# Kernel tuning notes

Measured on AMD Instinct MI355X. Metric: run time of the kernel, lower is better.

## Reference

```python
"""Two-layer hybrid decoder trunk with parallel head groups (Hymba-style) and adaLN conditioning.

Each layer is one mixer sub-layer with sandwich RMSNorm and adaLN shift/scale/gate from c:
  h   = RMSNorm_pre(x) * (1 + scale(c)) + shift(c)
  u   = h @ W_in                    (one combined projection, columns split among all head groups)
  y   = concat[FoX(8 heads), RWKV-7(4 heads), MultiPool(4 groups)] * SiLU(gate cols)
  x   = x + gate(c) * RMSNorm_post(y @ W_out)
All mixers are causal (position t reads positions <= t).

Inputs:  x (BATCH, SEQ, D_MODEL) float32, c (BATCH, D_MODEL) float32, per-layer weights stacked on a
         leading DEPTH axis.
Output:  (BATCH, SEQ, D_MODEL)
"""
import jax, jax.numpy as jnp
from jax import lax
import numpy as np

D_MODEL = 1024
BATCH = 8
SEQ = 4096
DEPTH = 2

HEAD_DIM = 64
FOX_HEADS = 8
FOX_W = FOX_HEADS * HEAD_DIM
RWKV_HEADS = 4
RWKV_W = RWKV_HEADS * HEAD_DIM
POOL_GROUPS = 4
POOL_GROUP_DIM = 64
POOL_W = POOL_GROUPS * POOL_GROUP_DIM
POOL_WINDOWS = (2, 4, 8, 16)
D_MIX = FOX_W + RWKV_W + POOL_W
RWKV_DECAY_RANK = 64
RWKV_ICL_RANK = 64
RWKV_SHIFT_W = 3 * RWKV_W + RWKV_DECAY_RANK + RWKV_ICL_RANK
Q_BLOCK = 128
NORM_EPS = 1e-6
RWKV_GN_EPS = 64e-5
DECAY_SCALE = float(np.exp(-0.5))
IN_SPLITS = (FOX_W, FOX_W, FOX_W, FOX_HEADS, RWKV_SHIFT_W, POOL_W, D_MIX)
D_IN = int(sum(IN_SPLITS))
IN_IDX = [int(i) for i in np.cumsum(IN_SPLITS)[:-1]]
RWKV_IDX = [int(i) for i in np.cumsum((RWKV_W, RWKV_W, RWKV_W, RWKV_DECAY_RANK))]


def rms_norm(z, g):
    zf = z.astype(jnp.float32)
    y = zf * lax.rsqrt(jnp.mean(zf * zf, axis=-1, keepdims=True) + NORM_EPS)
    return (y * g.astype(jnp.float32)).astype(z.dtype)


def token_shift(z):
    return jnp.pad(z, ((0, 0), (1, 0), (0, 0)))[:, :-1]


def fox_attention(q, k, v, f_logit, q_gain, k_gain, f_bias):
    """Forgetting attention: softmax(q k^T / sqrt(d) + cum[t] - cum[s]) over s <= t, 128-query blocks."""
    B, S, _ = q.shape

    def heads(z):
        return z.reshape(B, S, FOX_HEADS, HEAD_DIM).transpose(0, 2, 1, 3)

    qh = rms_norm(heads(q), q_gain).astype(jnp.float32) * (HEAD_DIM ** -0.5)
    kh = rms_norm(heads(k), k_gain).astype(jnp.float32)
    vh = heads(v).astype(jnp.float32)
    log_f = jax.nn.log_sigmoid((f_logit + f_bias).astype(jnp.float32))
    cum = jnp.cumsum(log_f, axis=1).transpose(0, 2, 1)
    outs = []
    for i in range(S // Q_BLOCK):
        q0 = i * Q_BLOCK
        L = q0 + Q_BLOCK
        s = jnp.einsum('bhqd,bhkd->bhqk', qh[:, :, q0:L], kh[:, :, :L])
        s = s + cum[:, :, q0:L, None] - cum[:, :, None, :L]
        causal = jnp.arange(L)[None, :] <= (q0 + jnp.arange(Q_BLOCK))[:, None]
        p = jax.nn.softmax(jnp.where(causal, s, -jnp.inf), axis=-1)
        outs.append(jnp.einsum('bhqk,bhkd->bhqd', p, vh[:, :, :L]))
    o = jnp.concatenate(outs, axis=2)
    return o.transpose(0, 2, 1, 3).reshape(B, S, FOX_W).astype(q.dtype)


def rwkv7_time_mix(z, mu, w0, w2, a0, a2, k_k, k_a, r_k, ln_g, ln_b):
    """RWKV-7 time mixing on the projected columns z (B,S,RWKV_SHIFT_W).
    State S (per head, N_v x N_k): S_t = S_{t-1} (diag(w_t) - kk^T (a*kk)) + v_t^T k_t ; o_t = S_t r_t."""
    B, S, _ = z.shape
    zf = z.astype(jnp.float32)
    zf = zf + (token_shift(zf) - zf) * mu.astype(jnp.float32)
    r, k, v, wd, ad = jnp.split(zf, RWKV_IDX, axis=-1)
    log_w = -DECAY_SCALE * jax.nn.sigmoid(w0 + jnp.tanh(wd) @ w2)
    a = jax.nn.sigmoid(a0 + ad @ a2)
    kk = (k * k_k).reshape(B, S, RWKV_HEADS, HEAD_DIM)
    kk = kk / jnp.maximum(jnp.linalg.norm(kk, axis=-1, keepdims=True), 1e-12)
    k = k * (1.0 + (a - 1.0) * k_a)

    def hd(t):
        return t.reshape(B, S, RWKV_HEADS, HEAD_DIM)

    rh, kh, vh, ah = hd(r), hd(k), hd(v), hd(a)
    wh = jnp.exp(hd(log_w))
    xs = tuple(t.transpose(1, 0, 2, 3) for t in (rh, wh, kh, vh, kk, ah))

    def step(state, inp):
        r_t, w_t, k_t, v_t, kk_t, a_t = inp
        sa = jnp.einsum('bhij,bhj->bhi', state, -kk_t)
        state = (state * w_t[:, :, None, :]
                 + sa[..., :, None] * (kk_t * a_t)[:, :, None, :]
                 + v_t[..., :, None] * k_t[:, :, None, :])
        return state, jnp.einsum('bhij,bhj->bhi', state, r_t)

    state0 = jnp.zeros((B, RWKV_HEADS, HEAD_DIM, HEAD_DIM), jnp.float32)
    _, o = lax.scan(step, state0, xs)
    o = o.transpose(1, 0, 2, 3)
    mean = jnp.mean(o, axis=-1, keepdims=True)
    var = jnp.mean(jnp.square(o - mean), axis=-1, keepdims=True)
    o = ((o - mean) * lax.rsqrt(var + RWKV_GN_EPS)).reshape(B, S, RWKV_W) * ln_g + ln_b
    bonus = jnp.sum(rh * kh * r_k, axis=-1, keepdims=True) * vh
    return (o + bonus.reshape(B, S, RWKV_W)).astype(z.dtype)


def trailing_mean(z, w):
    """Mean of z over positions max(0, t-w+1)..t via cumulative sums; z (B,S,C)."""
    S = z.shape[1]
    cs = jnp.pad(jnp.cumsum(z, axis=1), ((0, 0), (1, 0), (0, 0)))
    upper = cs[:, 1:]
    lower = jnp.pad(cs, ((0, 0), (w - 1, 0), (0, 0)))[:, :S]
    count = jnp.minimum(jnp.arange(S) + 1, w).astype(jnp.float32)
    return (upper - lower) / count[None, :, None]


def multiscale_pool(p, pool_w, pool_scale):
    """PoolFormer-style causal pooling: group g uses window POOL_WINDOWS[g]; (mean - token), per-group linear, per-channel scale."""
    B, S, _ = p.shape
    pf = p.astype(jnp.float32).reshape(B, S, POOL_GROUPS, POOL_GROUP_DIM)
    pooled = jnp.stack([trailing_mean(pf[:, :, g], w) - pf[:, :, g]
                        for g, w in enumerate(POOL_WINDOWS)], axis=2)
    y = jnp.einsum('bsgc,gcd->bsgd', pooled, pool_w.astype(jnp.float32))
    return (y.reshape(B, S, POOL_W) * pool_scale).astype(p.dtype)


def setup_inputs(seed: int = 0) -> dict:
    key = jax.random.key(seed)
    ks = jax.random.split(key, 24)
    nrm = lambda k, shape: jax.random.normal(k, shape, jnp.float32)
    L, D = DEPTH, D_MODEL
    return {
        "x": nrm(ks[0], (BATCH, SEQ, D)),
        "c": nrm(ks[1], (BATCH, D)),
        "ada_w": nrm(ks[2], (L, D, 3 * D)) * D ** -0.5,
        "ada_b": nrm(ks[3], (L, 3 * D)) * 0.02,
        "norm_pre": 1.0 + 0.05 * nrm(ks[4], (L, D)),
        "norm_post": 1.0 + 0.05 * nrm(ks[5], (L, D)),
        "w_in": nrm(ks[6], (L, D, D_IN)) * D ** -0.5,
        "fox_q_gain": 1.0 + 0.05 * nrm(ks[7], (L, HEAD_DIM)),
        "fox_k_gain": 1.0 + 0.05 * nrm(ks[8], (L, HEAD_DIM)),
        "fox_f_bias": 2.0 + 0.5 * nrm(ks[9], (L, FOX_HEADS)),
        "rwkv_mu": jax.random.uniform(ks[10], (L, RWKV_SHIFT_W), jnp.float32),
        "rwkv_w0": 0.5 * nrm(ks[11], (L, RWKV_W)),
        "rwkv_w2": nrm(ks[12], (L, RWKV_DECAY_RANK, RWKV_W)) * 0.1,
        "rwkv_a0": 0.1 * nrm(ks[13], (L, RWKV_W)),
        "rwkv_a2": nrm(ks[14], (L, RWKV_ICL_RANK, RWKV_W)) * 0.1,
        "rwkv_k_k": 0.85 + 0.05 * nrm(ks[15], (L, RWKV_W)),
        "rwkv_k_a": 1.0 + 0.05 * nrm(ks[16], (L, RWKV_W)),
        "rwkv_r_k": 0.1 * nrm(ks[17], (L, RWKV_HEADS, HEAD_DIM)),
        "rwkv_ln_g": 1.0 + 0.05 * nrm(ks[18], (L, RWKV_W)),
        "rwkv_ln_b": 0.02 * nrm(ks[19], (L, RWKV_W)),
        "pool_w": nrm(ks[20], (L, POOL_GROUPS, POOL_GROUP_DIM, POOL_GROUP_DIM)) * POOL_GROUP_DIM ** -0.5,
        "pool_scale": 1.0 + 0.1 * nrm(ks[21], (L, POOL_W)),
        "w_out": nrm(ks[22], (L, D_MIX, D)) * D_MIX ** -0.5,
    }


def reference(x, c, ada_w, ada_b, norm_pre, norm_post, w_in, fox_q_gain, fox_k_gain, fox_f_bias,
              rwkv_mu, rwkv_w0, rwkv_w2, rwkv_a0, rwkv_a2, rwkv_k_k, rwkv_k_a, rwkv_r_k,
              rwkv_ln_g, rwkv_ln_b, pool_w, pool_scale, w_out):
    for l in range(DEPTH):
        mod = jax.nn.silu(c) @ ada_w[l] + ada_b[l]
        shift, scale, gate = jnp.split(mod[:, None, :], 3, axis=-1)
        h = rms_norm(x, norm_pre[l]) * (1.0 + scale) + shift
        u = h @ w_in[l]
        q, k, v, f_logit, z_rwkv, p_pool, g = jnp.split(u, IN_IDX, axis=-1)
        y_fox = fox_attention(q, k, v, f_logit, fox_q_gain[l], fox_k_gain[l], fox_f_bias[l])
        y_rwkv = rwkv7_time_mix(z_rwkv, rwkv_mu[l], rwkv_w0[l], rwkv_w2[l], rwkv_a0[l], rwkv_a2[l],
                                rwkv_k_k[l], rwkv_k_a[l], rwkv_r_k[l], rwkv_ln_g[l], rwkv_ln_b[l])
        y_pool = multiscale_pool(p_pool, pool_w[l], pool_scale[l])
        y = jnp.concatenate([y_fox, y_rwkv, y_pool], axis=-1) * jax.nn.silu(g)
        x = x + gate * rms_norm(y @ w_out[l], norm_post[l])
    return x
```

## Files before the change

### kernel.hip

```cpp
#include <hip/hip_runtime.h>
#include <hip/hip_bf16.h>
#include <cstdio>
#include <cstdint>

constexpr int NB = 8, SEQ = 4096, DM = 1024, MTOK = NB * SEQ, NL = 2;
constexpr int D_IN = 3720, NU = 3840;
constexpr int UQ = 0, UK = 512, UV = 1024, UR = 1536  , UP = 2432  , UG = 2688  , UF = 3712  ;
constexpr int SQ = 0, SF = 1536, SR = 1544, SP = 2440, SG = 2696;
constexpr float C2 = 0.125f * 1.4426950408889634f;
constexpr float LOG2E = 1.4426950408889634f;
constexpr float DECAY_SCALE = 0.6065306597126334f;

typedef unsigned short bf16_t;
typedef short bf16x8 __attribute__((ext_vector_type(8)));
typedef float f32x4 __attribute__((ext_vector_type(4)));
typedef unsigned u32x4 __attribute__((ext_vector_type(4)));
typedef unsigned u32x2 __attribute__((ext_vector_type(2)));

__device__ __forceinline__ unsigned f2bf(float f) { unsigned u = __builtin_bit_cast(unsigned, f); return (u + 0x7fffu + ((u >> 16) & 1u)) >> 16; }
__device__ __forceinline__ unsigned pk2(float lo, float hi) { return f2bf(lo) | (f2bf(hi) << 16); }
__device__ __forceinline__ float bf2f(unsigned short b) { return __builtin_bit_cast(float, (unsigned)b << 16); }
__device__ __forceinline__ float bflo(unsigned w) { return __builtin_bit_cast(float, w << 16); }
__device__ __forceinline__ float bfhi(unsigned w) { return __builtin_bit_cast(float, w & 0xffff0000u); }
__device__ __forceinline__ float sigmoidf_(float x) { return 1.f / (1.f + __expf(-x)); }
// ... 143 lines not shown
#pragma unroll
            for (int bj = 0; bj < 2; ++bj)
#pragma unroll
                for (int n = 0; n < 2; ++n) gv[bj][n] = *(const f32x4*)(gp + 32 * bj + 4 * n);
            const int col0 = u.pn * BM + 64 * wc + 8 * fq;
#pragma unroll
            for (int ai = 0; ai < 2; ++ai)
#pragma unroll
                for (int m = 0; m < 4; ++m) {
                    float s = 0.f;
#pragma unroll
                    for (int bj = 0; bj < 2; ++bj)
#pragma unroll
                        for (int n = 0; n < 2; ++n) { const f32x4 x = acc[ai][bj][m][n]; s += (x[0] * x[0] + x[1] * x[1]) + (x[2] * x[2] + x[3] * x[3]); }
                    s += __shfl_xor(s, 16); s += __shfl_xor(s, 32);
                    const float sc = rsqrtf(s * (1.f / 64.f) + 1e-6f) * mult;
                    bf16_t* rowp = U + (size_t)(row0 + ai * HALF + m * 16) * ldc + col0;
#pragma unroll
                    for (int bj = 0; bj < 2; ++bj) { const f32x4 v0 = acc[ai][bj][m][0] * sc * gv[bj][0], v1 = acc[ai][bj][m][1] * sc * gv[bj][1];
                        u32x4 w; w.x = cvt_pk_bf16(v0[0], v0[1]); w.y = cvt_pk_bf16(v0[2], v0[3]); w.z = cvt_pk_bf16(v1[0], v1[1]); w.w = cvt_pk_bf16(v1[2], v1[3]);
                        *(u32x4*)(rowp + bj * 32) = w; }
                }
        } else {
            const int col0 = u.pn * BM + wc * 32 + 8 * fq;
#pragma unroll
            for (int ai = 0; ai < 2; ++ai)
#pragma unroll
                for (int m = 0; m < 4; ++m) { bf16_t* rowp = U + (size_t)(row0 + ai * HALF + m * 16) * ldc + col0;
#pragma unroll
                    for (int bj = 0; bj < 2; ++bj) { const f32x4 v0 = acc[ai][bj][m][0], v1 = acc[ai][bj][m][1];
                        u32x4 w; w.x = cvt_pk_bf16(v0[0], v0[1]); w.y = cvt_pk_bf16(v0[2], v0[3]); w.z = cvt_pk_bf16(v1[0], v1[1]); w.w = cvt_pk_bf16(v1[2], v1[3]);
                        *(u32x4*)(rowp + bj * HALF) = w; } }
        }
    }
};
struct EpiF32 {
    static constexpr bool PERM = false, AFTER_DRAIN = false;
    float* C; int ldc;
    __device__ __forceinline__ void operator()(const f32x4 (&acc)[2][2][4][2], const Unit& u, int wr, int wc, int fr, int fq) const {
        const int row0 = u.pm * BM + wr * 64 + fr, col0 = u.pn * BM + wc * 32 + 4 * fq;
#pragma unroll
        for (int ai = 0; ai < 2; ++ai)
#pragma unroll
            for (int m = 0; m < 4; ++m) { float* rowp = C + (size_t)(row0 + ai * HALF + m * 16) * ldc + col0;
#pragma unroll
                for (int bj = 0; bj < 2; ++bj)
#pragma unroll
                    for (int n = 0; n < 2; ++n) *(f32x4*)(rowp + bj * HALF + n * 16) = acc[ai][bj][m][n]; }
    }
};

template <class Epi, class Sched, bool ALIGN_EPI = false, bool SP2 = false>
__device__ __forceinline__ void gemm_phase(PG8_LAS unsigned char* lds, const Gemm g, const Sched& S, const Epi& E) {
    int tid_ = threadIdx.x; asm volatile("" : "+v"(tid_));
    const int tid = tid_, wid = __builtin_amdgcn_readfirstlane(tid >> 6), lane = tid & 63, wr = wid >> 2, wc = wid & 3, fr = lane & 15, fq = lane >> 4;
    const int K = g.K, nt = K / BK;
    unsigned voffA[2], voffB[2];
#pragma unroll
    for (int i = 0; i < 2; ++i) { int R, C; stage_rc(tid * 16 + i * 8192, R, C); const int Rb = Epi::PERM ? ((R & ~31) + perm32(R & 31)) : R;
        voffA[i] = (unsigned)(R * K + C) * 2u; voffB[i] = (unsigned)(Rb * K + C) * 2u; }
    const size_t kstep = (size_t)(BK * 2);
    const size_t hstep = (size_t)HALF * K * 2;
    const size_t tstep = 2 * hstep;
    const unsigned ldsw = (unsigned)wid * 1024u;
    const int aoff = lds_byte(wr * 64 + fr, fq * 8), boff = lds_byte(wc * 32 + fr, fq * 8);
#define PG8_SA(b, h) (((b) * 2 + (h)) * HTB)
// ... 433 lines not shown
            for (int b = 0; b < NB; ++b) acc[b] += sc[b][k] * w;
        }
#pragma unroll
        for (int b = 0; b < NB; ++b) red[kg][b][cl] = acc[b];
        __syncthreads();
        {
            const int b = tid >> 6;
            float s = p.ada_b[l * 3072 + n];
#pragma unroll
            for (int g = 0; g < 8; ++g) s += red[g][b][cl];
            mod[((size_t)l * NB + b) * 3072 + n] = s;
        }
        __syncthreads();
    }
}

__device__ __forceinline__ void row_h_store(const f32x4 (&v)[4], float rinv, const float* npre, const float* mod_lb, bf16_t* xnrow, int lane) {
#pragma unroll
    for (int j = 0; j < 4; ++j) {
        const int c = j * 256 + lane * 4;
        const f32x4 g = *(const f32x4*)(npre + c), sh = *(const f32x4*)(mod_lb + c), scl = *(const f32x4*)(mod_lb + 1024 + c);
        f32x4 h;
#pragma unroll
        for (int i = 0; i < 4; ++i) h[i] = v[j][i] * rinv * g[i] * (1.f + scl[i]) + sh[i];
        u32x2 w; w.x = pk2(h[0], h[1]); w.y = pk2(h[2], h[3]);
        *(u32x2*)(xnrow + c) = w;
    }
}
__device__ __forceinline__ void phase_rows(const Params& p, int mode, int l) {
    const int tid = otid(), lane = tid & 63, wv = tid >> 6;
    const int gw = blockIdx.x * 8 + wv, ngw = gridDim.x * 8;
    const float* mod = (const float*)(p.ws + WS_MOD);
    bf16_t* XN = (bf16_t*)(p.ws + WS_XN);
    const float* Z = (const float*)(p.ws + WS_Z);
    for (int m = gw; m < MTOK; m += ngw) {
        const int b = m / SEQ;
        f32x4 v[4];
        if (mode == 0) {
#pragma unroll
            for (int j = 0; j < 4; ++j) v[j] = *(const f32x4*)(p.x + (size_t)m * DM + j * 256 + lane * 4);
            float s = 0.f;
#pragma unroll
            for (int j = 0; j < 4; ++j) s += v[j][0] * v[j][0] + v[j][1] * v[j][1] + v[j][2] * v[j][2] + v[j][3] * v[j][3];
            const float rinv = rsqrtf(wave_sum(s) * (1.f / DM) + 1e-6f);
            row_h_store(v, rinv, p.norm_pre, mod + ((size_t)0 * NB + b) * 3072, XN + (size_t)m * DM, lane);
        } else {
            f32x4 z[4];
#pragma unroll
            for (int j = 0; j < 4; ++j) z[j] = *(const f32x4*)(Z + (size_t)m * DM + j * 256 + lane * 4);
            float s = 0.f;
#pragma unroll
            for (int j = 0; j < 4; ++j) s += z[j][0] * z[j][0] + z[j][1] * z[j][1] + z[j][2] * z[j][2] + z[j][3] * z[j][3];
            const float rz = rsqrtf(wave_sum(s) * (1.f / DM) + 1e-6f);
            const float* xold = (l == 0) ? p.x : p.out;
            const float* mod_lb = mod + ((size_t)l * NB + b) * 3072;
            float s2 = 0.f;
#pragma unroll
            for (int j = 0; j < 4; ++j) {
                const int c = j * 256 + lane * 4;
                const f32x4 xo = *(const f32x4*)(xold + (size_t)m * DM + c), gp = *(const f32x4*)(p.norm_post + l * DM + c), gt = *(const f32x4*)(mod_lb + 2048 + c);
#pragma unroll
                for (int i = 0; i < 4; ++i) { v[j][i] = xo[i] + gt[i] * (z[j][i] * rz * gp[i]); s2 += v[j][i] * v[j][i]; }
                *(f32x4*)(p.out + (size_t)m * DM + c) = v[j];
            }
            if (l + 1 < NL) {
                const float rinv = rsqrtf(wave_sum(s2) * (1.f / DM) + 1e-6f);
                row_h_store(v, rinv, p.norm_pre + (l + 1) * DM, mod + ((size_t)(l + 1) * NB + b) * 3072, XN + (size_t)m * DM, lane);
            }
        }
    }
}

template <int MODE>
__device__ __forceinline__ void phase_gemm_simple(unsigned char* lds, const bf16_t* A, const bf16_t* Bt, void* Cout, int M, int N, int K, const float* qg, const float* kg) {
    bf16_t (*As)[40] = (bf16_t (*)[40])lds;
    bf16_t (*Bs)[40] = (bf16_t (*)[40])(lds + 128 * 40 * 2);
    const int tid = otid(), lane = tid & 63, wv = tid >> 6;
    const int ntn = N / 64, ntm = M / 128;
    for (int it = blockIdx.x; it < ntm * ntn; it += gridDim.x) {
        const int tm = it / ntn, tn = it % ntn, m0 = tm * 128, n0 = tn * 64;
        f32x4 acc[4];
#pragma unroll
// ... 84 lines not shown
    }
}

typedef _Float16 h8 __attribute__((ext_vector_type(8)));
typedef _Float16 h4 __attribute__((ext_vector_type(4)));
typedef float f32x2 __attribute__((ext_vector_type(2)));
template <int CTRL> __device__ __forceinline__ float dpp_add(float x) {
    const int y = __builtin_amdgcn_update_dpp(0, __builtin_bit_cast(int, x), CTRL, 0xF, 0xF, true);
    return x + __builtin_bit_cast(float, y);
}
__device__ __forceinline__ float row16_sum(float x) {
    x = dpp_add<0xB1>(x); x = dpp_add<0x4E>(x); x = dpp_add<0x141>(x); x = dpp_add<0x140>(x); return x;
}
__device__ __forceinline__ float wave_sum_fast(float x) {
    x = row16_sum(x);
    { const unsigned xi = __builtin_bit_cast(unsigned, x); auto rr = __builtin_amdgcn_permlane16_swap(xi, xi, false, false); const unsigned r0 = rr[0], r1 = rr[1]; x = __builtin_bit_cast(float, r0) + __builtin_bit_cast(float, r1); }
    { const unsigned xi = __builtin_bit_cast(unsigned, x); auto rr = __builtin_amdgcn_permlane32_swap(xi, xi, false, false); const unsigned r0 = rr[0], r1 = rr[1]; x = __builtin_bit_cast(float, r0) + __builtin_bit_cast(float, r1); }
    return x;
}
__device__ __forceinline__ f32x4 mma_nt16(f32x4 acc, const LAS unsigned char* A, int pa, const LAS unsigned char* Bt, int pb, int K, int lane) {
    const LAS unsigned char* ap = A + (lane & 15) * pa + (lane >> 4) * 16;
    const LAS unsigned char* bp = Bt + (lane & 15) * pb + (lane >> 4) * 16;
#pragma unroll
    for (int k = 0; k < K; k += 32) {
        const bf16x8 a = *(const LAS bf16x8*)(ap + 2 * k), b = *(const LAS bf16x8*)(bp + 2 * k);
        acc = __builtin_amdgcn_mfma_f32_16x16x32_bf16(a, b, acc, 0, 0, 0);
    }
    return acc;
}
constexpr int CK_W2T = 0, CK_A2T = 9216, CK_XW = 18432, CK_XA = 23040, CK_SWF = 27648, CK_SAF = 35968, CK_TOT = 44288, CK_EGL = 46336;
constexpr int CK_KT = 46592, CK_RT = 51200, CK_BH = 55808, CK_KH = 60416, CK_RHS = 65024, CK_VT = 81920, CK_BBT = 87040, CK_KBT = 92160, CK_LF = 97280;
constexpr int CK_AAK = 101888, CK_AQB = 104448, CK_AQK = 107008, CK_W1T = 109568, CK_W2N = 114688, CK_OUT = 119808;
constexpr int P72 = 144, P40 = 80, PSF = 65 * 4, PRHS = 132 * 4, PLF = 36 * 4;
__device__ __forceinline__ void phase_rwkv_chunk(const Params& p, int l, unsigned char* lds_) {
    LAS unsigned char* lds = (LAS unsigned char*)lds_;
    const int tid = otid(), lane = tid & 63, wv = __builtin_amdgcn_readfirstlane(tid >> 6);
    const int h = (int)blockIdx.x & 3, c = h * 64 + lane;
    const bf16_t* U = (const bf16_t*)(p.ws + WS_U);
    float* BON = (float*)(p.ws + WS_BON);
    unsigned char* CHK = p.ws + WS_CHK;
    for (int e = tid; e < 2 * 64 * 64; e += NTHREADS) {
        const int which = e >> 12, k = (e >> 6) & 63, cc = e & 63;
        const float v = (which ? p.a2 : p.w2)[((size_t)l * 64 + k) * 256 + h * 64 + cc];
        *(LAS bf16_t*)(lds + (which ? CK_A2T : CK_W2T) + cc * P72 + k * 2) = (bf16_t)f2bf(v);
    }
    const float mur = p.mu[l * 896 + c], muk = p.mu[l * 896 + 256 + c], muv = p.mu[l * 896 + 512 + c], muw = p.mu[l * 896 + 768 + lane], mua = p.mu[l * 896 + 832 + lane];
    const float w0c = p.w0[l * 256 + c], a0c = p.a0[l * 256 + c], kkc = p.k_k[l * 256 + c], kac = p.k_a[l * 256 + c], rkc = p.r_k[l * 256 + c];
    const int fr = lane & 15, fq = lane >> 4;
    unsigned short xr[5], xk[5], xv[5], xw_[5], xa_[5];
#define CK_LOAD(qq) do { const int b_ = (qq) / NCHK, ch_ = (qq) % NCHK; const bf16_t* ub = U + ((size_t)b_ * SEQ + ch_ * 32 + 4 * wv) * NU + UR; const bool first_ = (ch_ == 0 && wv == 0); \
        _Pragma("unroll") for (int u = 0; u < 5; ++u) { const bf16_t* q_ = ub + (ptrdiff_t)(u - 1 + ((u == 0 && first_) ? 1 : 0)) * NU; \
            xr[u] = q_[c]; xk[u] = q_[256 + c]; xv[u] = q_[512 + c]; xw_[u] = q_[768 + lane]; xa_[u] = q_[832 + lane]; } } while (0)
    if (((int)blockIdx.x >> 2) < NB * NCHK) CK_LOAD((int)blockIdx.x >> 2);
    for (int q = (int)blockIdx.x >> 2; q < NB * NCHK; q += (int)gridDim.x >> 2) {
        const int b = q / NCHK, ch = q % NCHK;
        int lz_ = 0; asm volatile("" : "+v"(lz_)); LAS unsigned char* L_ = lds + lz_;
        const size_t m0 = (size_t)b * SEQ + ch * 32;
        float rl[4], kl[4], vl[4];
        {
            const bool first = (ch == 0 && wv == 0);
#pragma unroll
            for (int u = 0; u < 4; ++u) {
                const float pz = (u == 0 && first) ? 0.f : 1.f;
                const float rc = bf2f(xr[u + 1]), kc = bf2f(xk[u + 1]), vc = bf2f(xv[u + 1]), wc = bf2f(xw_[u + 1]), ac = bf2f(xa_[u + 1]);
                rl[u] = rc + (bf2f(xr[u]) * pz - rc) * mur; kl[u] = kc + (bf2f(xk[u]) * pz - kc) * muk; vl[u] = vc + (bf2f(xv[u]) * pz - vc) * muv;
                const float wl = wc + (bf2f(xw_[u]) * pz - wc) * muw, al = ac + (bf2f(xa_[u]) * pz - ac) * mua;
                const int t = 4 * wv + u;
                *(LAS bf16_t*)(L_ + CK_XW + t * P72 + lane * 2) = (bf16_t)f2bf(tanhf(wl));
                *(LAS bf16_t*)(L_ + CK_XA + t * P72 + lane * 2) = (bf16_t)f2bf(al);
            }
            const int qn = q + ((int)gridDim.x >> 2);
            if (qn < NB * NCHK) CK_LOAD(qn);
        }
        __syncthreads();
        {
            const int mi = wv >> 2, tr = (wv >> 1) & 1;
#pragma unroll
            for (int i = 0; i < 2; ++i) {
                const int tc = 2 * (wv & 1) + i;
                f32x4 acc = {0.f, 0.f, 0.f, 0.f};
                acc = mma_nt16(acc, L_ + (mi ? CK_XA : CK_XW) + 16 * tr * P72, P72, L_ + (mi ? CK_A2T : CK_W2T) + 16 * tc * P72, P72, 64, lane);
#pragma unroll
                for (int r = 0; r < 4; ++r) *(LAS float*)(L_ + (mi ? CK_SAF : CK_SWF) + (16 * tr + 4 * fq + r) * PSF + (16 * tc + fr) * 4) = acc[r];
            }
        }
        __syncthreads();
        float lw[4], kkv[4], ktv[4], bbv[4], gl[4];
        {
            float run = 0.f;
#pragma unroll
            for (int u = 0; u < 4; ++u) {
                const int t = 4 * wv + u;
                const float sw = *(const LAS float*)(L_ + CK_SWF + t * PSF + lane * 4) + w0c, sa = *(const LAS float*)(L_ + CK_SAF + t * PSF + lane * 4) + a0c;
                lw[u] = -DECAY_SCALE * sigmoidf_(sw);
                const float a = sigmoidf_(sa);
                const float kx = kl[u] * kkc;
                kkv[u] = kx / fmaxf(sqrtf(wave_sum_fast(kx * kx)), 1e-12f);
                ktv[u] = kl[u] * (1.f + (a - 1.f) * kac); bbv[u] = kkv[u] * a;
                const float bs = wave_sum_fast(rl[u] * ktv[u] * rkc);
                if (lane == 0) BON[(m0 + t) * 4 + h] = bs;
                run += lw[u]; gl[u] = run;
            }
            *(LAS float*)(L_ + CK_TOT + (wv * 64 + lane) * 4) = run;
        }
        __syncthreads();
        {
            float off = 0.f, tot = 0.f;
#pragma unroll
            for (int g = 0; g < 8; ++g) { const float x = *(const LAS float*)(L_ + CK_TOT + (g * 64 + lane) * 4); tot += x; off += (g < wv) ? x : 0.f; }
            if (wv == 0) *(LAS float*)(L_ + CK_EGL + lane * 4) = __expf(tot);
            unsigned vp[2], bp[2], kp[2];
#pragma unroll
            for (int u = 0; u < 4; ++u) {
                const int t = 4 * wv + u;
                const float G = off + gl[u];
                const float e1 = __expf(G - lw[u]), e2 = __expf(G), inv = __expf(-G), el = __expf(tot - G);
                const float ktl = kkv[u] * e1;
                *(LAS bf16_t*)(L_ + CK_KT + t * P72 + lane * 2) = (bf16_t)f2bf(ktl);
                *(LAS float*)(L_ + CK_RHS + t * PRHS + lane * 4) = ktl;
                *(LAS bf16_t*)(L_ + CK_RT + t * P72 + lane * 2) = (bf16_t)f2bf(rl[u] * e2);
                *(LAS bf16_t*)(L_ + CK_BH + t * P72 + lane * 2) = (bf16_t)f2bf(bbv[u] * inv);
                *(LAS bf16_t*)(L_ + CK_KH + t * P72 + lane * 2) = (bf16_t)f2bf(ktv[u] * inv);
                const unsigned vb = f2bf(vl[u]), bb_ = f2bf(bbv[u] * el), kb_ = f2bf(ktv[u] * el);
                if (u & 1) { vp[u >> 1] |= vb << 16; bp[u >> 1] |= bb_ << 16; kp[u >> 1] |= kb_ << 16; } else { vp[u >> 1] = vb; bp[u >> 1] = bb_; kp[u >> 1] = kb_; }
            }
            *(LAS u32x2*)(L_ + CK_VT + lane * P40 + wv * 8) = (u32x2){vp[0], vp[1]};
            *(LAS u32x2*)(L_ + CK_BBT + lane * P40 + wv * 8) = (u32x2){bp[0], bp[1]};
            *(LAS u32x2*)(L_ + CK_KBT + lane * P40 + wv * 8) = (u32x2){kp[0], kp[1]};
        }
        __syncthreads();
        {
            const int mi = wv >> 1, tr = wv & 1;
            const LAS unsigned char* A = L_ + ((mi < 2) ? CK_KT : CK_RT) + 16 * tr * P72;
            const LAS unsigned char* Bm = L_ + ((mi & 1) ? CK_KH : CK_BH);
#pragma unroll
            for (int tc = 0; tc < 2; ++tc) {
                f32x4 acc = {0.f, 0.f, 0.f, 0.f};
                acc = mma_nt16(acc, A, P72, Bm + 16 * tc * P72, P72, 64, lane);
#pragma unroll
                for (int r = 0; r < 4; ++r) {
                    const int t = 16 * tr + 4 * fq + r, s_ = 16 * tc + fr;
                    const float x = (mi < 2 ? (s_ < t) : (s_ <= t)) ? acc[r] : 0.f;
                    if (mi == 0) *(LAS float*)(L_ + CK_LF + s_ * PLF + t * 4) = x;
                    else *(LAS bf16_t*)(L_ + (mi == 1 ? CK_AAK : (mi == 2 ? CK_AQB : CK_AQK)) + t * P40 + s_ * 2) = (bf16_t)f2bf(x);
                }
            }
        }
        __syncthreads();
        {
            const int tr = wv >> 2, ic = wv & 3;
            f32x4 acc = {0.f, 0.f, 0.f, 0.f};
            acc = mma_nt16(acc, L_ + CK_AAK + 16 * tr * P40, P40, L_ + CK_VT + 16 * ic * P40, P40, 32, lane);
#pragma unroll
            for (int r = 0; r < 4; ++r) *(LAS float*)(L_ + CK_RHS + (16 * tr + 4 * fq + r) * PRHS + (64 + 16 * ic + fr) * 4) = acc[r];
        }
        __syncthreads();
        {
            const int col = tid >> 2, part = tid & 3;
            LAS unsigned char* colp = L_ + CK_RHS + col * 4;
#pragma unroll 1
            for (int B = 0; B < 4; ++B) {
                float acc[8];
#pragma unroll
                for (int i = 0; i < 8; ++i) acc[i] = (part == 0) ? *(const LAS float*)(colp + (8 * B + i) * PRHS) : 0.f;
#pragma unroll 2
                for (int s_ = part; s_ < 8 * B; s_ += 4) {
                    const float ws = *(const LAS float*)(colp + s_ * PRHS);
                    const f32x4 l0 = *(const LAS f32x4*)(L_ + CK_LF + s_ * PLF + (8 * B) * 4), l1 = *(const LAS f32x4*)(L_ + CK_LF + s_ * PLF + (8 * B + 4) * 4);
#pragma unroll
                    for (int i = 0; i < 4; ++i) { acc[i] -= l0[i] * ws; acc[4 + i] -= l1[i] * ws; }
                }
#pragma unroll
                for (int i = 0; i < 8; ++i) { acc[i] = dpp_add<0xB1>(acc[i]); acc[i] = dpp_add<0x4E>(acc[i]); }
                f32x4 lb[7][2];
#pragma unroll
                for (int i = 0; i < 7; ++i) { lb[i][0] = *(const LAS f32x4*)(L_ + CK_LF + (8 * B + i) * PLF + (8 * B) * 4); lb[i][1] = *(const LAS f32x4*)(L_ + CK_LF + (8 * B + i) * PLF + (8 * B + 4) * 4); }
#pragma unroll
                for (int i = 0; i < 7; ++i)
#pragma unroll
                    for (int i2 = i + 1; i2 < 8; ++i2) acc[i2] -= lb[i][i2 >> 2][i2 & 3] * acc[i];
                if (part == 0) {
#pragma unroll
                    for (int i = 0; i < 8; ++i) *(LAS float*)(colp + (8 * B + i) * PRHS) = acc[i];
                }
                if (part == 0) {
                    u32x4 w; w.x = pk2(-acc[0], -acc[1]); w.y = pk2(-acc[2], -acc[3]); w.z = pk2(-acc[4], -acc[5]); w.w = pk2(-acc[6], -acc[7]);
                    *(LAS u32x4*)(L_ + (col < 64 ? CK_W1T : CK_W2N) + (col & 63) * P40 + B * 16) = w;
                }
                asm volatile("s_waitcnt lgkmcnt(0)" ::: "memory");
            }
        }
        __syncthreads();
        {
            {
                const int tr = wv >> 2, cc = wv & 3;
                f32x4 acc;
#pragma unroll
                for (int r = 0; r < 4; ++r) acc[r] = bf2f(*(const LAS bf16_t*)(L_ + CK_RT + (16 * tr + 4 * fq + r) * P72 + (16 * cc + fr) * 2));
                acc = mma_nt16(acc, L_ + CK_AQB + 16 * tr * P40, P40, L_ + CK_W1T + 16 * cc * P40, P40, 32, lane);
#pragma unroll
                for (int r = 0; r < 4; ++r) *(LAS bf16_t*)(L_ + CK_OUT + (16 * tr + 4 * fq + r) * 128 + (16 * cc + fr) * 2) = (bf16_t)f2bf(acc[r]);
                f32x4 ac2 = {0.f, 0.f, 0.f, 0.f};
                ac2 = mma_nt16(ac2, L_ + CK_AQK + 16 * tr * P40, P40, L_ + CK_VT + 16 * cc * P40, P40, 32, lane);
                ac2 = mma_nt16(ac2, L_ + CK_AQB + 16 * tr * P40, P40, L_ + CK_W2N + 16 * cc * P40, P40, 32, lane);
#pragma unroll
                for (int r = 0; r < 4; ++r) *(LAS bf16_t*)(L_ + CK_OUT + 4096 + (16 * tr + 4 * fq + r) * 128 + (16 * cc + fr) * 2) = (bf16_t)f2bf(ac2[r]);
            }
#pragma unroll
            for (int i = 0; i < 2; ++i) {
                const int tl = 2 * wv + i, rr = tl >> 2, cc = tl & 3;
                f32x4 acc = {0.f, 0.f, 0.f, 0.f};
                acc = mma_nt16(acc, L_ + CK_BBT + 16 * rr * P40, P40, L_ + CK_W1T + 16 * cc * P40, P40, 32, lane);
#pragma unroll
                for (int r = 0; r < 4; ++r) { const int jp = 16 * rr + 4 * fq + r, j = 16 * cc + fr;
                    const float x = acc[r] + ((jp == j) ? *(const LAS float*)(L_ + CK_EGL + j * 4) : 0.f);
                    *(LAS bf16_t*)(L_ + CK_OUT + 8192 + jp * 128 + j * 2) = (bf16_t)f2bf(x); }
                f32x4 ac2 = {0.f, 0.f, 0.f, 0.f};
                ac2 = mma_nt16(ac2, L_ + CK_VT + 16 * rr * P40, P40, L_ + CK_KBT + 16 * cc * P40, P40, 32, lane);
                ac2 = mma_nt16(ac2, L_ + CK_W2N + 16 * rr * P40, P40, L_ + CK_BBT + 16 * cc * P40, P40, 32, lane);
#pragma unroll
                for (int r = 0; r < 4; ++r) *(LAS bf16_t*)(L_ + CK_OUT + 16384 + (16 * rr + 4 * fq + r) * 128 + (16 * cc + fr) * 2) = (bf16_t)f2bf(ac2[r]);
            }
        }
        __syncthreads();
        {
            unsigned char* dst = CHK + ((size_t)(b * 4 + h) * NCHK + ch) * CHK_B;
#pragma unroll
            for (int i = 0; i < 3; ++i) *(u32x4*)(dst + (i * NTHREADS + tid) * 16) = *(const LAS u32x4*)(L_ + CK_OUT + (i * NTHREADS + tid) * 16);
        }
        __syncthreads();
    }
}

#undef CK_LOAD
__device__ __forceinline__ void glds16g(const void* gsrc, unsigned lds_dst) { unsigned keep;
    asm volatile("s_mov_b32 %0, m0\n\ts_mov_b32 m0, %2\n\ts_nop 0\n\tglobal_load_lds_dwordx4 %1, off\n\ts_mov_b32 m0, %0" : "=&s"(keep) : "v"(gsrc), "s"(lds_dst) : "memory"); }
constexpr int CN_NBUF = 5, CN_RING = 0, CN_SB = CN_NBUF * CHK_B;
__device__ __forceinline__ void phase_rwkv_chain(const Params& p, unsigned char* lds_, int bh) {
    LAS unsigned char* lds = (LAS unsigned char*)lds_;
    const int tid = otid(), lane = tid & 63, wv = __builtin_amdgcn_readfirstlane(tid >> 6);
    const int fr = lane & 15, fq = lane >> 4, b = bh >> 2, h = bh & 3;
    const unsigned char* rec = p.ws + WS_CHK + (size_t)bh * NCHK * CHK_B;
    float* O32 = (float*)(p.ws + WS_O32);
    const unsigned lds0 = (unsigned)(size_t)lds;
#define CN_DMA(cc) do { const unsigned char* g = rec + (size_t)(cc) * CHK_B + tid * 16; const unsigned d = (unsigned)__builtin_amdgcn_readfirstlane((int)(lds0 + CN_RING + ((cc) % CN_NBUF) * CHK_B + wv * 1024)); \
        glds16g(g, d); glds16g(g + 8192, d + 8192); glds16g(g + 16384, d + 16384); } while (0)
    for (int e = tid; e < 2 * 64 * 72 / 2; e += NTHREADS) *(LAS unsigned*)(lds + CN_SB + e * 4) = 0u;
    CN_DMA(0); CN_DMA(1); CN_DMA(2); CN_DMA(3);
    asm volatile("s_waitcnt vmcnt(0) lgkmcnt(0)\n\ts_barrier" ::: "memory");
#pragma unroll 1
    for (int cc = 0; cc < NCHK; ++cc) {
        if (cc + 4 < NCHK) CN_DMA(cc + 4);
        int lz_ = 0; asm volatile("" : "+v"(lz_)); LAS unsigned char* L_ = lds + lz_;
        const LAS unsigned char* R = L_ + CN_RING + (cc % CN_NBUF) * CHK_B;
// ... 68 lines not shown
#pragma unroll
    for (int i = 0; i < 16; ++i) {
        const int t = t0 + i;
        const float cur = bf2f(xc[i]);
        s += cur;
        const int cnt = (t + 1 < W) ? t + 1 : W;
        const float yv = (s * __builtin_amdgcn_rcpf((float)cnt) - cur) * scl;
        const float gv = bf2f(gg[i]);
        yp[(size_t)i * DM] = (bf16_t)f2bf(yv * gv * __builtin_amdgcn_rcpf(1.f + __expf(-gv)));
        const int k = i - W + 1;
        s -= (k >= 0) ? bf2f(xc[k >= 0 ? k : 0]) : bf2f(xp[k < 0 ? -k - 1 : 0]);
    }
}
__device__ __forceinline__ void phase_pool(const Params& p, int l) {
    const bf16_t* U = (const bf16_t*)(p.ws + WS_U);
    bf16_t* Y = (bf16_t*)(p.ws + WS_Y);
    const int tid = otid(), c = tid & 255, sub = tid >> 8, g = __builtin_amdgcn_readfirstlane(c >> 6);
    const float scl = p.pool_scale[l * 256 + c];
    for (int it = blockIdx.x * 2 + sub; it < MTOK / 16; it += gridDim.x * 2) {
        const int m0 = it * 16, t0 = m0 % SEQ;
        const bf16_t* up = U + (size_t)m0 * NU + UP + c;
        bf16_t* yp = Y + (size_t)m0 * DM + 768 + c;
        if (g == 0) pool_item<2>(up, yp, t0, scl); else if (g == 1) pool_item<4>(up, yp, t0, scl); else if (g == 2) pool_item<8>(up, yp, t0, scl); else pool_item<16>(up, yp, t0, scl);
    }
}

__global__ void __launch_bounds__(NTHREADS, 2) mega_fwd(Params p) {
    extern __shared__ __attribute__((aligned(16))) unsigned char lds[];
    volatile LAS unsigned* MISC = (volatile LAS unsigned*)((LAS unsigned char*)lds + MISC_OFF);
    if (threadIdx.x < 32) MISC[threadIdx.x] = 0u;
    __syncthreads();
    XcdBarrier bar = xcd_barrier_post((unsigned*)(p.ws + WS_CTL) + CW_BAR, MISC + 8);
#define GRID_BAR() do { XcdBarrier b_ = bar; unsigned* bp_ = (unsigned*)(p.ws + WS_CTL) + CW_BAR; asm volatile("" : "+s"(bp_)); b_.bar = bp_; xcd_barrier(b_); } while (0)
    bf16_t* XN = (bf16_t*)(p.ws + WS_XN); bf16_t* Y = (bf16_t*)(p.ws + WS_Y); bf16_t* U = (bf16_t*)(p.ws + WS_U); float* Z = (float*)(p.ws + WS_Z);

    phase_weights(p, lds);
    phase_mod(p, lds);
    GRID_BAR();
    phase_rows(p, 0, 0);
    GRID_BAR();
#pragma unroll 1
    for (int l = 0; l < NL; ++l) {
        const bf16_t* WT = (const bf16_t*)(p.ws + WS_WT) + (size_t)l * NU * DM;
        const bf16_t* WOT = (const bf16_t*)(p.ws + WS_WOT) + (size_t)l * DM * DM;
        {
            pg8::Gemm g{XN, WT, MTOK, NU, DM}; pg8::StaticOrder S; S.init(MTOK, NU, (int)gridDim.x, (int)blockIdx.x);
            pg8::EpiU E{U, p.q_gain + l * 64, p.k_gain + l * 64, NU};
            pg8::gemm_phase<pg8::EpiU, pg8::StaticOrder, true, true>((LAS unsigned char*)lds, g, S, E);
        }
        GRID_BAR();
        phase_cum(p, l, lds);
        phase_rwkv_chunk(p, l, lds);
        phase_pool(p, l);
        GRID_BAR();
        if (blockIdx.x < NB * 4) phase_rwkv_chain(p, lds, (int)blockIdx.x);
        {
            const attn_body::AttnTensors AT{(const attn_body::bf16*)(U + UQ), (const attn_body::bf16*)(U + UK), (const attn_body::bf16*)(U + UV), (const attn_body::bf16*)(U + UG),
                                            (const float*)(p.ws + WS_CB), (attn_body::bf16*)Y};
            const attn_body::QueueOrder S{(unsigned*)(p.ws + WS_CTL) + CW_ATTQ + l * 64, MISC + 16};
            attn_body::attn_phase<attn_body::QueueOrder>((char*)lds, AT, S);
        }
        GRID_BAR();
        phase_rwkv_fin(p, l);
        GRID_BAR();
        {
            pg8::Gemm g{Y, WOT, MTOK, DM, DM}; pg8::StaticOrder S; S.init(MTOK, DM, (int)gridDim.x, (int)blockIdx.x);
            pg8::EpiF32 E{Z, DM};
            pg8::gemm_phase<pg8::EpiF32, pg8::StaticOrder, true, true>((LAS unsigned char*)lds, g, S, E);
        }
        GRID_BAR();
        phase_rows(p, 1, l);
        if (l + 1 < NL) GRID_BAR();
    }
}

extern "C" void kernel_launch(void* const* d_in, const int* in_sizes, int n_in, void* d_out, int out_size, void* d_ws, size_t ws_size, hipStream_t stream) {
    static int grid = 0;
    if (grid == 0) {
        if (n_in != 23 || ws_size < WS_END) { fprintf(stderr, "kernel_launch: unexpected n_in %d / ws_size %zu\n", n_in, ws_size); grid = -1; return; }
        int dev = 0, cus = 0, per_cu = 0;
        if (hipGetDevice(&dev) != hipSuccess || hipDeviceGetAttribute(&cus, hipDeviceAttributeMultiprocessorCount, dev) != hipSuccess) { grid = -1; return; }
        if (hipFuncSetAttribute((const void*)mega_fwd, hipFuncAttributeMaxDynamicSharedMemorySize, LDS_BYTES) != hipSuccess) { fprintf(stderr, "kernel_launch: hipFuncSetAttribute failed\n"); grid = -1; return; }
        if (hipOccupancyMaxActiveBlocksPerMultiprocessor(&per_cu, (const void*)mega_fwd, NTHREADS, LDS_BYTES) != hipSuccess || per_cu < 1) { fprintf(stderr, "kernel_launch: occupancy query failed (%d)\n", per_cu); grid = -1; return; }
        grid = cus;
        if (grid <= NB * 8) { fprintf(stderr, "kernel_launch: grid %d too small\n", grid); grid = -1; return; }
    }
    if (grid < 0) return;
    (void)hipMemsetAsync((char*)d_ws + WS_CTL, 0, CTL_ZERO_BYTES, stream);
    Params p{};
    const float** f = (const float**)&p;
    for (int i = 0; i < 23; ++i) f[i] = (const float*)d_in[i];
    p.out = (float*)d_out; p.ws = (unsigned char*)d_ws;
    void* args[] = {&p};
    hipError_t e = hipLaunchCooperativeKernel((const void*)mega_fwd, dim3(grid), dim3(NTHREADS), args, LDS_BYTES, stream);
    if (e != hipSuccess) fprintf(stderr, "cooperative launch failed: %s (grid %d)\n", hipGetErrorString(e), grid);
}
```

Before: 1.933 ms.

## Store out-projection result as bf16 and streamline RWKV chunk math

```diff
diff --git a/kernel.hip b/kernel.hip
--- a/kernel.hip
+++ b/kernel.hip
@@ -199,6 +199,21 @@
                         u32x4 w; w.x = cvt_pk_bf16(v0[0], v0[1]); w.y = cvt_pk_bf16(v0[2], v0[3]); w.z = cvt_pk_bf16(v1[0], v1[1]); w.w = cvt_pk_bf16(v1[2], v1[3]);
                         *(u32x4*)(rowp + bj * HALF) = w; } }
         }
+    }
+};
+struct EpiB16 {
+    static constexpr bool PERM = true, AFTER_DRAIN = false;
+    bf16_t* C; int ldc;
+    __device__ __forceinline__ void operator()(const f32x4 (&acc)[2][2][4][2], const Unit& u, int wr, int wc, int fr, int fq) const {
+        const int row0 = u.pm * BM + wr * 64 + fr, col0 = u.pn * BM + wc * 32 + 8 * fq;
+#pragma unroll
+        for (int ai = 0; ai < 2; ++ai)
+#pragma unroll
+            for (int m = 0; m < 4; ++m) { bf16_t* rowp = C + (size_t)(row0 + ai * HALF + m * 16) * ldc + col0;
+#pragma unroll
+                for (int bj = 0; bj < 2; ++bj) { const f32x4 v0 = acc[ai][bj][m][0], v1 = acc[ai][bj][m][1];
+                    u32x4 w; w.x = cvt_pk_bf16(v0[0], v0[1]); w.y = cvt_pk_bf16(v0[2], v0[3]); w.z = cvt_pk_bf16(v1[0], v1[1]); w.w = cvt_pk_bf16(v1[2], v1[3]);
+                    *(u32x4*)(rowp + bj * HALF) = w; } }
     }
 };
 struct EpiF32 {
@@ -698,7 +713,7 @@
     const int gw = blockIdx.x * 8 + wv, ngw = gridDim.x * 8;
     const float* mod = (const float*)(p.ws + WS_MOD);
     bf16_t* XN = (bf16_t*)(p.ws + WS_XN);
-    const float* Z = (const float*)(p.ws + WS_Z);
+    const bf16_t* Z = (const bf16_t*)(p.ws + WS_Z);
     for (int m = gw; m < MTOK; m += ngw) {
         const int b = m / SEQ;
         f32x4 v[4];
@@ -713,7 +728,7 @@
         } else {
             f32x4 z[4];
 #pragma unroll
-            for (int j = 0; j < 4; ++j) z[j] = *(const f32x4*)(Z + (size_t)m * DM + j * 256 + lane * 4);
+            for (int j = 0; j < 4; ++j) { const u32x2 zw = *(const u32x2*)(Z + (size_t)m * DM + j * 256 + lane * 4); z[j] = (f32x4){bflo(zw.x), bfhi(zw.x), bflo(zw.y), bfhi(zw.y)}; }
             float s = 0.f;
 #pragma unroll
             for (int j = 0; j < 4; ++j) s += z[j][0] * z[j][0] + z[j][1] * z[j][1] + z[j][2] * z[j][2] + z[j][3] * z[j][3];
@@ -864,6 +879,11 @@
 constexpr int CK_KT = 46592, CK_RT = 51200, CK_BH = 55808, CK_KH = 60416, CK_RHS = 65024, CK_VT = 81920, CK_BBT = 87040, CK_KBT = 92160, CK_LF = 97280;
 constexpr int CK_AAK = 101888, CK_AQB = 104448, CK_AQK = 107008, CK_W1T = 109568, CK_W2N = 114688, CK_OUT = 119808;
 constexpr int P72 = 144, P40 = 80, PSF = 65 * 4, PRHS = 132 * 4, PLF = 36 * 4;
+__device__ __forceinline__ float fsigmoid(float x) { return __builtin_amdgcn_rcpf(1.f + __expf(-x)); }
+__device__ __forceinline__ float ftanh(float x) { return 1.f - 2.f * __builtin_amdgcn_rcpf(1.f + __expf(2.f * x)); }
+typedef float f32x2c __attribute__((ext_vector_type(2))); typedef __bf16 bf16x2c __attribute__((ext_vector_type(2)));
+__device__ __forceinline__ unsigned cvtpk(float lo, float hi) { const f32x2c v = {lo, hi}; const bf16x2c b = __builtin_convertvector(v, bf16x2c); return __builtin_bit_cast(unsigned, b); }
+__device__ __forceinline__ bf16_t cvt1(float x) { return (bf16_t)(cvtpk(x, x) & 0xffffu); }
 __device__ __forceinline__ void phase_rwkv_chunk(const Params& p, int l, unsigned char* lds_) {
     LAS unsigned char* lds = (LAS unsigned char*)lds_;
     const int tid = otid(), lane = tid & 63, wv = __builtin_amdgcn_readfirstlane(tid >> 6);
@@ -874,7 +894,7 @@
     for (int e = tid; e < 2 * 64 * 64; e += NTHREADS) {
         const int which = e >> 12, k = (e >> 6) & 63, cc = e & 63;
         const float v = (which ? p.a2 : p.w2)[((size_t)l * 64 + k) * 256 + h * 64 + cc];
-        *(LAS bf16_t*)(lds + (which ? CK_A2T : CK_W2T) + cc * P72 + k * 2) = (bf16_t)f2bf(v);
+        *(LAS bf16_t*)(lds + (which ? CK_A2T : CK_W2T) + cc * P72 + k * 2) = cvt1(v);
     }
     const float mur = p.mu[l * 896 + c], muk = p.mu[l * 896 + 256 + c], muv = p.mu[l * 896 + 512 + c], muw = p.mu[l * 896 + 768 + lane], mua = p.mu[l * 896 + 832 + lane];
     const float w0c = p.w0[l * 256 + c], a0c = p.a0[l * 256 + c], kkc = p.k_k[l * 256 + c], kac = p.k_a[l * 256 + c], rkc = p.r_k[l * 256 + c];
@@ -898,8 +918,8 @@
                 rl[u] = rc + (bf2f(xr[u]) * pz - rc) * mur; kl[u] = kc + (bf2f(xk[u]) * pz - kc) * muk; vl[u] = vc + (bf2f(xv[u]) * pz - vc) * muv;
                 const float wl = wc + (bf2f(xw_[u]) * pz - wc) * muw, al = ac + (bf2f(xa_[u]) * pz - ac) * mua;
                 const int t = 4 * wv + u;
-                *(LAS bf16_t*)(L_ + CK_XW + t * P72 + lane * 2) = (bf16_t)f2bf(tanhf(wl));
-                *(LAS bf16_t*)(L_ + CK_XA + t * P72 + lane * 2) = (bf16_t)f2bf(al);
+                *(LAS bf16_t*)(L_ + CK_XW + t * P72 + lane * 2) = cvt1(ftanh(wl));
+                *(LAS bf16_t*)(L_ + CK_XA + t * P72 + lane * 2) = cvt1(al);
             }
             const int qn = q + ((int)gridDim.x >> 2);
             if (qn < NB * NCHK) CK_LOAD(qn);
@@ -924,10 +944,10 @@
             for (int u = 0; u < 4; ++u) {
                 const int t = 4 * wv + u;
                 const float sw = *(const LAS float*)(L_ + CK_SWF + t * PSF + lane * 4) + w0c, sa = *(const LAS float*)(L_ + CK_SAF + t * PSF + lane * 4) + a0c;
-                lw[u] = -DECAY_SCALE * sigmoidf_(sw);
-                const float a = sigmoidf_(sa);
+                lw[u] = -DECAY_SCALE * fsigmoid(sw);
+                const float a = fsigmoid(sa);
                 const float kx = kl[u] * kkc;
-                kkv[u] = kx / fmaxf(sqrtf(wave_sum_fast(kx * kx)), 1e-12f);
+                kkv[u] = kx * __builtin_amdgcn_rsqf(fmaxf(wave_sum_fast(kx * kx), 1e-24f));
                 ktv[u] = kl[u] * (1.f + (a - 1.f) * kac); bbv[u] = kkv[u] * a;
                 const float bs = wave_sum_fast(rl[u] * ktv[u] * rkc);
                 if (lane == 0) BON[(m0 + t) * 4 + h] = bs;
@@ -940,25 +960,25 @@
             float off = 0.f, tot = 0.f;
 #pragma unroll
             for (int g = 0; g < 8; ++g) { const float x = *(const LAS float*)(L_ + CK_TOT + (g * 64 + lane) * 4); tot += x; off += (g < wv) ? x : 0.f; }
-            if (wv == 0) *(LAS float*)(L_ + CK_EGL + lane * 4) = __expf(tot);
-            unsigned vp[2], bp[2], kp[2];
+            const float etot = __expf(tot);
+            if (wv == 0) *(LAS float*)(L_ + CK_EGL + lane * 4) = etot;
+            float bbe[4], kte[4];
 #pragma unroll
             for (int u = 0; u < 4; ++u) {
                 const int t = 4 * wv + u;
                 const float G = off + gl[u];
-                const float e1 = __expf(G - lw[u]), e2 = __expf(G), inv = __expf(-G), el = __expf(tot - G);
+                const float e1 = __expf(G - lw[u]), e2 = __expf(G), inv = __builtin_amdgcn_rcpf(e2), el = etot * inv;
                 const float ktl = kkv[u] * e1;
-                *(LAS bf16_t*)(L_ + CK_KT + t * P72 + lane * 2) = (bf16_t)f2bf(ktl);
+                *(LAS bf16_t*)(L_ + CK_KT + t * P72 + lane * 2) = cvt1(ktl);
                 *(LAS float*)(L_ + CK_RHS + t * PRHS + lane * 4) = ktl;
-                *(LAS bf16_t*)(L_ + CK_RT + t * P72 + lane * 2) = (bf16_t)f2bf(rl[u] * e2);
-                *(LAS bf16_t*)(L_ + CK_BH + t * P72 + lane * 2) = (bf16_t)f2bf(bbv[u] * inv);
-                *(LAS bf16_t*)(L_ + CK_KH + t * P72 + lane * 2) = (bf16_t)f2bf(ktv[u] * inv);
-                const unsigned vb = f2bf(vl[u]), bb_ = f2bf(bbv[u] * el), kb_ = f2bf(ktv[u] * el);
-                if (u & 1) { vp[u >> 1] |= vb << 16; bp[u >> 1] |= bb_ << 16; kp[u >> 1] |= kb_ << 16; } else { vp[u >> 1] = vb; bp[u >> 1] = bb_; kp[u >> 1] = kb_; }
-            }
-            *(LAS u32x2*)(L_ + CK_VT + lane * P40 + wv * 8) = (u32x2){vp[0], vp[1]};
-            *(LAS u32x2*)(L_ + CK_BBT + lane * P40 + wv * 8) = (u32x2){bp[0], bp[1]};
-            *(LAS u32x2*)(L_ + CK_KBT + lane * P40 + wv * 8) = (u32x2){kp[0], kp[1]};
+                *(LAS bf16_t*)(L_ + CK_RT + t * P72 + lane * 2) = cvt1(rl[u] * e2);
+                *(LAS bf16_t*)(L_ + CK_BH + t * P72 + lane * 2) = cvt1(bbv[u] * inv);
+                *(LAS bf16_t*)(L_ + CK_KH + t * P72 + lane * 2) = cvt1(ktv[u] * inv);
+                bbe[u] = bbv[u] * el; kte[u] = ktv[u] * el;
+            }
+            *(LAS u32x2*)(L_ + CK_VT + lane * P40 + wv * 8) = (u32x2){cvtpk(vl[0], vl[1]), cvtpk(vl[2], vl[3])};
+            *(LAS u32x2*)(L_ + CK_BBT + lane * P40 + wv * 8) = (u32x2){cvtpk(bbe[0], bbe[1]), cvtpk(bbe[2], bbe[3])};
+            *(LAS u32x2*)(L_ + CK_KBT + lane * P40 + wv * 8) = (u32x2){cvtpk(kte[0], kte[1]), cvtpk(kte[2], kte[3])};
         }
         __syncthreads();
         {
@@ -973,8 +993,8 @@
                 for (int r = 0; r < 4; ++r) {
                     const int t = 16 * tr + 4 * fq + r, s_ = 16 * tc + fr;
                     const float x = (mi < 2 ? (s_ < t) : (s_ <= t)) ? acc[r] : 0.f;
-                    if (mi == 0) *(LAS float*)(L_ + CK_LF + s_ * PLF + t * 4) = x;
-                    else *(LAS bf16_t*)(L_ + (mi == 1 ? CK_AAK : (mi == 2 ? CK_AQB : CK_AQK)) + t * P40 + s_ * 2) = (bf16_t)f2bf(x);
+                    if (mi == 0) *(LAS float*)(L_ + CK_LF + s_ * PLF + (((t & 3) << 3) + (t >> 2)) * 4) = x;
+                    else *(LAS bf16_t*)(L_ + (mi == 1 ? CK_AAK : (mi == 2 ? CK_AQB : CK_AQK)) + t * P40 + s_ * 2) = cvt1(x);
                 }
             }
         }
@@ -988,39 +1008,25 @@
         }
         __syncthreads();
         {
-            const int col = tid >> 2, part = tid & 3;
-            LAS unsigned char* colp = L_ + CK_RHS + col * 4;
-#pragma unroll 1
-            for (int B = 0; B < 4; ++B) {
-                float acc[8];
-#pragma unroll
-                for (int i = 0; i < 8; ++i) acc[i] = (part == 0) ? *(const LAS float*)(colp + (8 * B + i) * PRHS) : 0.f;
-#pragma unroll 2
-                for (int s_ = part; s_ < 8 * B; s_ += 4) {
-                    const float ws = *(const LAS float*)(colp + s_ * PRHS);
-                    const f32x4 l0 = *(const LAS f32x4*)(L_ + CK_LF + s_ * PLF + (8 * B) * 4), l1 = *(const LAS f32x4*)(L_ + CK_LF + s_ * PLF + (8 * B + 4) * 4);
-#pragma unroll
-                    for (int i = 0; i < 4; ++i) { acc[i] -= l0[i] * ws; acc[4 + i] -= l1[i] * ws; }
-                }
-#pragma unroll
-                for (int i = 0; i < 8; ++i) { acc[i] = dpp_add<0xB1>(acc[i]); acc[i] = dpp_add<0x4E>(acc[i]); }
-                f32x4 lb[7][2];
-#pragma unroll
-                for (int i = 0; i < 7; ++i) { lb[i][0] = *(const LAS f32x4*)(L_ + CK_LF + (8 * B + i) * PLF + (8 * B) * 4); lb[i][1] = *(const LAS f32x4*)(L_ + CK_LF + (8 * B + i) * PLF + (8 * B + 4) * 4); }
-#pragma unroll
-                for (int i = 0; i < 7; ++i)
-#pragma unroll
-                    for (int i2 = i + 1; i2 < 8; ++i2) acc[i2] -= lb[i][i2 >> 2][i2 & 3] * acc[i];
-                if (part == 0) {
-#pragma unroll
-                    for (int i = 0; i < 8; ++i) *(LAS float*)(colp + (8 * B + i) * PRHS) = acc[i];
-                }
-                if (part == 0) {
-                    u32x4 w; w.x = pk2(-acc[0], -acc[1]); w.y = pk2(-acc[2], -acc[3]); w.z = pk2(-acc[4], -acc[5]); w.w = pk2(-acc[6], -acc[7]);
-                    *(LAS u32x4*)(L_ + (col < 64 ? CK_W1T : CK_W2N) + (col & 63) * P40 + B * 16) = w;
-                }
-                asm volatile("s_waitcnt lgkmcnt(0)" ::: "memory");
-            }
+            const int col = tid >> 2, pq = tid & 3;
+            float acc[8];
+#pragma unroll
+            for (int i = 0; i < 8; ++i) acc[i] = *(const LAS float*)(L_ + CK_RHS + (4 * i + pq) * PRHS + col * 4);
+            const LAS unsigned char* lp = L_ + CK_LF + pq * 32;
+#pragma unroll
+            for (int s_ = 0; s_ < 31; ++s_) {
+                const f32x4 l0 = *(const LAS f32x4*)(lp + s_ * PLF), l1 = *(const LAS f32x4*)(lp + s_ * PLF + 16);
+                const int xi_ = __builtin_bit_cast(int, acc[s_ >> 2]); int src;
+                switch (s_ & 3) { case 0: src = __builtin_amdgcn_update_dpp(0, xi_, 0x00, 0xF, 0xF, true); break; case 1: src = __builtin_amdgcn_update_dpp(0, xi_, 0x55, 0xF, 0xF, true); break;
+                                  case 2: src = __builtin_amdgcn_update_dpp(0, xi_, 0xAA, 0xF, 0xF, true); break; default: src = __builtin_amdgcn_update_dpp(0, xi_, 0xFF, 0xF, 0xF, true); break; }
+                const float ws = __builtin_bit_cast(float, src);
+#pragma unroll
+                for (int i = 0; i < 4; ++i) { acc[i] -= l0[i] * ws; acc[4 + i] -= l1[i] * ws; }
+                if ((s_ & 7) == 7) asm volatile("" ::: "memory");
+            }
+            LAS unsigned char* dst = L_ + (col < 64 ? CK_W1T : CK_W2N) + (col & 63) * P40;
+#pragma unroll
+            for (int i = 0; i < 8; ++i) *(LAS bf16_t*)(dst + (4 * i + pq) * 2) = cvt1(-acc[i]);
         }
         __syncthreads();
         {
@@ -1031,12 +1037,12 @@
                 for (int r = 0; r < 4; ++r) acc[r] = bf2f(*(const LAS bf16_t*)(L_ + CK_RT + (16 * tr + 4 * fq + r) * P72 + (16 * cc + fr) * 2));
                 acc = mma_nt16(acc, L_ + CK_AQB + 16 * tr * P40, P40, L_ + CK_W1T + 16 * cc * P40, P40, 32, lane);
 #pragma unroll
-                for (int r = 0; r < 4; ++r) *(LAS bf16_t*)(L_ + CK_OUT + (16 * tr + 4 * fq + r) * 128 + (16 * cc + fr) * 2) = (bf16_t)f2bf(acc[r]);
+                for (int r = 0; r < 4; ++r) *(LAS bf16_t*)(L_ + CK_OUT + (16 * tr + 4 * fq + r) * 128 + (16 * cc + fr) * 2) = cvt1(acc[r]);
                 f32x4 ac2 = {0.f, 0.f, 0.f, 0.f};
                 ac2 = mma_nt16(ac2, L_ + CK_AQK + 16 * tr * P40, P40, L_ + CK_VT + 16 * cc * P40, P40, 32, lane);
                 ac2 = mma_nt16(ac2, L_ + CK_AQB + 16 * tr * P40, P40, L_ + CK_W2N + 16 * cc * P40, P40, 32, lane);
 #pragma unroll
-                for (int r = 0; r < 4; ++r) *(LAS bf16_t*)(L_ + CK_OUT + 4096 + (16 * tr + 4 * fq + r) * 128 + (16 * cc + fr) * 2) = (bf16_t)f2bf(ac2[r]);
+                for (int r = 0; r < 4; ++r) *(LAS bf16_t*)(L_ + CK_OUT + 4096 + (16 * tr + 4 * fq + r) * 128 + (16 * cc + fr) * 2) = cvt1(ac2[r]);
             }
 #pragma unroll
             for (int i = 0; i < 2; ++i) {
@@ -1046,12 +1052,12 @@
 #pragma unroll
                 for (int r = 0; r < 4; ++r) { const int jp = 16 * rr + 4 * fq + r, j = 16 * cc + fr;
                     const float x = acc[r] + ((jp == j) ? *(const LAS float*)(L_ + CK_EGL + j * 4) : 0.f);
-                    *(LAS bf16_t*)(L_ + CK_OUT + 8192 + jp * 128 + j * 2) = (bf16_t)f2bf(x); }
+                    *(LAS bf16_t*)(L_ + CK_OUT + 8192 + jp * 128 + j * 2) = cvt1(x); }
                 f32x4 ac2 = {0.f, 0.f, 0.f, 0.f};
                 ac2 = mma_nt16(ac2, L_ + CK_VT + 16 * rr * P40, P40, L_ + CK_KBT + 16 * cc * P40, P40, 32, lane);
                 ac2 = mma_nt16(ac2, L_ + CK_W2N + 16 * rr * P40, P40, L_ + CK_BBT + 16 * cc * P40, P40, 32, lane);
 #pragma unroll
-                for (int r = 0; r < 4; ++r) *(LAS bf16_t*)(L_ + CK_OUT + 16384 + (16 * rr + 4 * fq + r) * 128 + (16 * cc + fr) * 2) = (bf16_t)f2bf(ac2[r]);
+                for (int r = 0; r < 4; ++r) *(LAS bf16_t*)(L_ + CK_OUT + 16384 + (16 * rr + 4 * fq + r) * 128 + (16 * cc + fr) * 2) = cvt1(ac2[r]);
             }
         }
         __syncthreads();
@@ -1186,7 +1192,7 @@
     __syncthreads();
     XcdBarrier bar = xcd_barrier_post((unsigned*)(p.ws + WS_CTL) + CW_BAR, MISC + 8);
 #define GRID_BAR() do { XcdBarrier b_ = bar; unsigned* bp_ = (unsigned*)(p.ws + WS_CTL) + CW_BAR; asm volatile("" : "+s"(bp_)); b_.bar = bp_; xcd_barrier(b_); } while (0)
-    bf16_t* XN = (bf16_t*)(p.ws + WS_XN); bf16_t* Y = (bf16_t*)(p.ws + WS_Y); bf16_t* U = (bf16_t*)(p.ws + WS_U); float* Z = (float*)(p.ws + WS_Z);
+    bf16_t* XN = (bf16_t*)(p.ws + WS_XN); bf16_t* Y = (bf16_t*)(p.ws + WS_Y); bf16_t* U = (bf16_t*)(p.ws + WS_U); bf16_t* Z = (bf16_t*)(p.ws + WS_Z);
 
     phase_weights(p, lds);
     phase_mod(p, lds);
@@ -1219,8 +1225,8 @@
         GRID_BAR();
         {
             pg8::Gemm g{Y, WOT, MTOK, DM, DM}; pg8::StaticOrder S; S.init(MTOK, DM, (int)gridDim.x, (int)blockIdx.x);
-            pg8::EpiF32 E{Z, DM};
-            pg8::gemm_phase<pg8::EpiF32, pg8::StaticOrder, true, true>((LAS unsigned char*)lds, g, S, E);
+            pg8::EpiB16 E{Z, DM};
+            pg8::gemm_phase<pg8::EpiB16, pg8::StaticOrder, true, true>((LAS unsigned char*)lds, g, S, E);
         }
         GRID_BAR();
         phase_rows(p, 1, l);
```

New measurement: 1.823 ms. 1.06x faster.
